# Kernel optimization log

Measured on AMD Instinct MI355X. Metric: run time of the kernel, lower is better.

## Reference

```python
import math
import jax, jax.numpy as jnp
from jax import lax
import numpy as np

D_MODEL = 1024
BATCH = 8
SEQ = 4096
DEPTH = 4

CTX_LEN = 256
GRID_W = 64
HEAD_DIM = 64
A_HEADS = 8
A_KV_HEADS = 2
A_GROUP = A_HEADS // A_KV_HEADS
A_WINDOW = 128
A_BLOCK = 128
B_HEADS = 4
NA_ROWS = 8
NA_COLS = 16
NA_QCOLS = 16
C_HEADS = 4
C_Q_RANK = 256
C_KV_RANK = 128
C_NOPE = 64
C_ROPE = 32
C_V = 64
C_BLOCK = 128
MIX_WIDTH = A_HEADS * HEAD_DIM + B_HEADS * HEAD_DIM + C_HEADS * C_V
IN_WIDTHS = (A_HEADS * HEAD_DIM, A_KV_HEADS * HEAD_DIM, A_KV_HEADS * HEAD_DIM,
             B_HEADS * HEAD_DIM, B_HEADS * HEAD_DIM, B_HEADS * HEAD_DIM,
             C_Q_RANK, C_KV_RANK, C_ROPE)
IN_WIDTH = (A_HEADS + 2 * A_KV_HEADS + 3 * B_HEADS) * HEAD_DIM + C_Q_RANK + C_KV_RANK + C_ROPE
D_FF = 4 * D_MODEL
N_MOD = 6
ROPE_BASE = 10000.0
EPS = 1e-6
NEG_INF = -1e30


def rmsnorm(x, g):
    xf = x.astype(jnp.float32)
    y = xf * lax.rsqrt(jnp.mean(jnp.square(xf), axis=-1, keepdims=True) + EPS)
    return (y * g.astype(jnp.float32)).astype(x.dtype)


def modulate(h, shift, scale):
    return h * (1 + scale) + shift


def split_cols(p):
    outs, off = [], 0
    for w in IN_WIDTHS:
        outs.append(p[..., off:off + w])
        off += w
    return outs


def split_heads(t, h):
    return t.reshape(*t.shape[:-1], h, t.shape[-1] // h)


def rope_1d(x, pos):
    half = x.shape[-1] // 2
    freqs = ROPE_BASE ** (-jnp.arange(half, dtype=jnp.float32) / half)
    ang = pos.astype(jnp.float32)[:, None] * freqs
    cos = jnp.cos(ang)[:, None, :].astype(x.dtype)
    sin = jnp.sin(ang)[:, None, :].astype(x.dtype)
    x1, x2 = x[..., :half], x[..., half:]
    return jnp.concatenate([x1 * cos - x2 * sin, x1 * sin + x2 * cos], axis=-1)


def axial_rope(x, row, col):
    n = x.shape[-1] // 2
    return jnp.concatenate([rope_1d(x[..., :n], row), rope_1d(x[..., n:], col)], axis=-1)


def joint_softmax(parts, sink=None):
    parts = [p.astype(jnp.float32) for p in parts]
    m = parts[0].max(axis=-1, keepdims=True)
    for p in parts[1:]:
        m = jnp.maximum(m, p.max(axis=-1, keepdims=True))
    if sink is not None:
        sink = sink.astype(jnp.float32)
        m = jnp.maximum(m, sink)
    exps = [jnp.exp(p - m) for p in parts]
    denom = exps[0].sum(axis=-1, keepdims=True)
    for e in exps[1:]:
        denom = denom + e.sum(axis=-1, keepdims=True)
    if sink is not None:
        denom = denom + jnp.exp(sink - m)
    return [e / denom for e in exps]


def dense_attention(q, k, v, sink=None):
    scale = q.shape[-1] ** -0.5
    s = jnp.einsum('bqhd,bkhd->bhqk', q, k) * scale
    (p,) = joint_softmax([s], None if sink is None else sink[:, None, None])
    return jnp.einsum('bhqk,bkhd->bqhd', p.astype(v.dtype), v)


def windowed_gqa(q, k, v, k_ctx, v_ctx, sink):
    B, S, _, d = q.shape
    nb = S // A_BLOCK
    qb = q.reshape(B, nb, A_BLOCK, A_KV_HEADS, A_GROUP, d)
    pad = ((0, 0), (A_BLOCK, A_BLOCK), (0, 0), (0, 0))

    def band(t):
        tb = jnp.pad(t, pad).reshape(B, nb + 2, A_BLOCK, A_KV_HEADS, d)
        return jnp.concatenate([tb[:, :-2], tb[:, 1:-1], tb[:, 2:]], axis=2)

    kb, vb = band(k), band(v)
    qi = np.arange(A_BLOCK)[:, None]
    ks = np.arange(3 * A_BLOCK)[None, :]
    rel = ks - A_BLOCK - qi
    kpos = (np.arange(nb)[:, None, None] - 1) * A_BLOCK + ks[None]
    mask = (np.abs(rel)[None] <= A_WINDOW) & (kpos >= 0) & (kpos < S)
    scale = d ** -0.5
    s_loc = jnp.einsum('bnqkgd,bnskd->bnkgqs', qb, kb) * scale
    s_loc = jnp.where(mask[None, :, None, None], s_loc.astype(jnp.float32), NEG_INF)
    s_ctx = jnp.einsum('bnqkgd,bckd->bnkgqc', qb, k_ctx) * scale
    p_loc, p_ctx = joint_softmax([s_loc, s_ctx], sink.reshape(A_KV_HEADS, A_GROUP)[:, :, None, None])
    o = (jnp.einsum('bnkgqs,bnskd->bnqkgd', p_loc.astype(v.dtype), vb)
         + jnp.einsum('bnkgqc,bckd->bnqkgd', p_ctx.astype(v.dtype), v_ctx))
    return o.reshape(B, S, A_HEADS * d)


def na_layout(rows):
    kr, kc = min(NA_ROWS, rows), NA_COLS
    qr, qc = math.gcd(rows, NA_ROWS), NA_QCOLS
    krb, kcb = min(qr - 1 + kr, rows), min(qc - 1 + kc, GRID_W)
    nrb, ncb = rows // qr, GRID_W // qc
    q_r = np.arange(nrb)[:, None] * qr + np.arange(qr)[None, :]
    q_c = np.arange(ncb)[:, None] * qc + np.arange(qc)[None, :]
    w_r = np.clip(q_r - kr // 2, 0, rows - kr)
    w_c = np.clip(q_c - kc // 2, 0, GRID_W - kc)
    k_r = np.minimum(w_r[:, 0], rows - krb)[:, None] + np.arange(krb)[None, :]
    k_c = np.minimum(w_c[:, 0], GRID_W - kcb)[:, None] + np.arange(kcb)[None, :]
    qr6 = q_r[:, None, :, None, None, None]
    qc6 = q_c[None, :, None, :, None, None]
    wr6 = w_r[:, None, :, None, None, None]
    wc6 = w_c[None, :, None, :, None, None]
    kr6 = k_r[:, None, None, None, :, None]
    kc6 = k_c[None, :, None, None, None, :]
    shape6 = (nrb, ncb, qr, qc, krb, kcb)

    def flat(a):
        return np.broadcast_to(a, shape6).reshape(nrb, ncb, qr * qc, krb * kcb)

    mask = flat((kr6 >= wr6) & (kr6 < wr6 + kr) & (kc6 >= wc6) & (kc6 < wc6 + kc))
    d_r = flat(np.clip(kr6 - qr6, 1 - NA_ROWS, NA_ROWS - 1) + NA_ROWS - 1)
    d_c = flat(np.clip(kc6 - qc6, 1 - NA_COLS, NA_COLS - 1) + NA_COLS - 1)
    key_tok = (k_r[:, None, :, None] * GRID_W + k_c[None, :, None, :]).reshape(nrb, ncb, krb * kcb)
    return qr, qc, nrb, ncb, mask, d_r, d_c, key_tok


def neighbourhood_attention(q, k, v, k_ctx, v_ctx, rpb):
    B, S, H, d = q.shape
    rows = S // GRID_W
    qr, qc, nrb, ncb, mask, d_r, d_c, key_tok = na_layout(rows)
    qb = q.reshape(B, nrb, qr, ncb, qc, H, d).transpose(0, 1, 3, 2, 4, 5, 6).reshape(B, nrb, ncb, qr * qc, H, d)
    kg = k[:, key_tok]
    vg = v[:, key_tok]
    scale = d ** -0.5
    bias = rpb[:, d_r, d_c].transpose(1, 2, 0, 3, 4)
    s_loc = jnp.einsum('bijqhd,bijkhd->bijhqk', qb, kg) * scale
    s_loc = jnp.where(mask[:, :, None], s_loc.astype(jnp.float32) + bias.astype(jnp.float32), NEG_INF)
    s_ctx = jnp.einsum('bijqhd,bchd->bijhqc', qb, k_ctx) * scale
    p_loc, p_ctx = joint_softmax([s_loc, s_ctx])
    o = (jnp.einsum('bijhqk,bijkhd->bijqhd', p_loc.astype(v.dtype), vg)
         + jnp.einsum('bijhqc,bchd->bijqhd', p_ctx.astype(v.dtype), v_ctx))
    o = o.reshape(B, nrb, ncb, qr, qc, H, d).transpose(0, 1, 3, 2, 4, 5, 6)
    return o.reshape(B, S, H * d)


def mla_q(cq, g, w_uq):
    q = split_heads(rmsnorm(cq, g) @ w_uq, C_HEADS)
    return q[..., :C_NOPE], q[..., C_NOPE:]


def mla_kv(ckv, g, w_ukv):
    kv = split_heads(rmsnorm(ckv, g) @ w_ukv, C_HEADS)
    return kv[..., :C_NOPE], kv[..., C_NOPE:]


def mla_latent(q_nope, q_rope, k_nope, k_rope, v, kn_ctx, kr_ctx, v_ctx):
    B, S, H, _ = q_nope.shape
    kn_all = jnp.concatenate([k_nope, kn_ctx], axis=1)
    kr_all = jnp.concatenate([k_rope, kr_ctx], axis=1)
    v_all = jnp.concatenate([v, v_ctx], axis=1)
    scale = (C_NOPE + C_ROPE) ** -0.5
    nb = S // C_BLOCK

    def block(args):
        qn, qp = args
        s = jnp.einsum('bqhd,bkhd->bhqk', qn, kn_all) + jnp.einsum('bqhr,bkr->bhqk', qp, kr_all)
        (p,) = joint_softmax([s * scale])
        return jnp.einsum('bhqk,bkhd->bqhd', p.astype(v_all.dtype), v_all)

    def to_blocks(t):
        return jnp.moveaxis(t.reshape(B, nb, C_BLOCK, *t.shape[2:]), 1, 0)

    o = lax.map(block, (to_blocks(q_nope), to_blocks(q_rope)))
    return jnp.moveaxis(o, 0, 1).reshape(B, S, H * C_V)


def sq_relu_mlp(h, w1, w2):
    return jnp.square(jax.nn.relu(h @ w1)) @ w2


def setup_inputs(seed: int = 0) -> dict:
    key = jax.random.key(seed)
    ks = jax.random.split(key, 19)

    def nrm(k, shape, s):
        return jax.random.normal(k, shape, jnp.float32) * s

    def gain(k, shape):
        return 1.0 + 0.1 * jax.random.normal(k, shape, jnp.float32)

    return {
        'x': nrm(ks[0], (BATCH, SEQ, D_MODEL), 1.0),
        'c': nrm(ks[1], (BATCH, D_MODEL), 1.0),
        'ctx': nrm(ks[2], (BATCH, CTX_LEN, D_MODEL), 1.0),
        'c_ctx': nrm(ks[3], (D_MODEL,), 1.0),
        'w_ada': nrm(ks[4], (DEPTH, D_MODEL, N_MOD * D_MODEL), 0.5 * D_MODEL ** -0.5),
        'b_ada': nrm(ks[5], (DEPTH, N_MOD * D_MODEL), 0.02),
        'norm1_g': gain(ks[6], (DEPTH, D_MODEL)),
        'norm2_g': gain(ks[7], (DEPTH, D_MODEL)),
        'w_in': nrm(ks[8], (DEPTH, D_MODEL, IN_WIDTH), D_MODEL ** -0.5),
        'attn_sink': nrm(ks[9], (DEPTH, A_HEADS), 0.5),
        'na_rpb': nrm(ks[10], (DEPTH, B_HEADS, 2 * NA_ROWS - 1, 2 * NA_COLS - 1), 0.2),
        'mla_q_norm_g': gain(ks[11], (DEPTH, C_Q_RANK)),
        'mla_w_uq': nrm(ks[12], (DEPTH, C_Q_RANK, C_HEADS * (C_NOPE + C_ROPE)), C_Q_RANK ** -0.5),
        'mla_kv_norm_g': gain(ks[13], (DEPTH, C_KV_RANK)),
        'mla_w_ukv': nrm(ks[14], (DEPTH, C_KV_RANK, C_HEADS * (C_NOPE + C_V)), C_KV_RANK ** -0.5),
        'w_out': nrm(ks[15], (DEPTH, MIX_WIDTH, D_MODEL), MIX_WIDTH ** -0.5),
        'w_mlp_in': nrm(ks[16], (DEPTH, D_MODEL, D_FF), D_MODEL ** -0.5),
        'w_mlp_out': nrm(ks[17], (DEPTH, D_FF, D_MODEL), D_FF ** -0.5),
        'final_norm_g': gain(ks[18], (D_MODEL,)),
    }


def reference(x, c, ctx, c_ctx, w_ada, b_ada, norm1_g, norm2_g, w_in, attn_sink, na_rpb,
              mla_q_norm_g, mla_w_uq, mla_kv_norm_g, mla_w_ukv, w_out, w_mlp_in, w_mlp_out,
              final_norm_g):
    B, S, _ = x.shape
    C = ctx.shape[1]
    tok = jnp.arange(S)
    row, col = tok // GRID_W, tok % GRID_W
    silu_c = jax.nn.silu(c)
    silu_cc = jax.nn.silu(c_ctx)
    for l in range(DEPTH):
        last = l == DEPTH - 1
        mod_x = jnp.split((silu_c @ w_ada[l] + b_ada[l])[:, None, :], N_MOD, axis=-1)
        mod_c = jnp.split(silu_cc @ w_ada[l] + b_ada[l], N_MOD, axis=-1)

        hx = modulate(rmsnorm(x, norm1_g[l]), mod_x[0], mod_x[1])
        hc = modulate(rmsnorm(ctx, norm1_g[l]), mod_c[0], mod_c[1])
        xa_q, xa_k, xa_v, xb_q, xb_k, xb_v, xc_q, xc_kv, xc_kr = split_cols(hx @ w_in[l])
        ca_q, ca_k, ca_v, cb_q, cb_k, cb_v, cc_q, cc_kv, cc_kr = split_cols(hc @ w_in[l])

# ... rest of the reference not shown
```

## Files before the change

### kernel.hip

```cpp
#include <hip/hip_runtime.h>
#include <hip/hip_cooperative_groups.h>
#include <cstdio>
#include <cstdint>
namespace cg = cooperative_groups;
namespace pg8 {
#define PG8_LAS __attribute__((address_space(3)))
typedef unsigned short bf16_t;
typedef short bf16x8 __attribute__((ext_vector_type(8)));
typedef float f32x4 __attribute__((ext_vector_type(4)));
typedef unsigned u32x4 __attribute__((ext_vector_type(4)));
constexpr int BM = 256, BK = 64, HALF = 128, HTB = HALF * BK * 2  , STAGE_BYTES = 8 * HTB, NXCD = 8, WGM = 8;

__host__ __device__ __forceinline__ int lds_byte(int r, int c) { const int st = (r >> 4) * 2 + (c >> 5), rr = r & 15, cc = c & 31, ob = rr * 64 + cc * 2; return st * 1024 + (ob ^ (((ob >> 9) & 1) << 5)); }
__host__ __device__ __forceinline__ void stage_rc(int b, int& R, int& C) { const int st = b / 1024, sb = b % 1024, swz = sb ^ (((sb >> 9) & 1) << 5); R = (st >> 1) * 16 + swz / 64; C = (st & 1) * 32 + (swz % 64) / 2; }
__host__ __device__ __forceinline__ int perm32(int rho) { const int n = rho >> 4, i = rho & 15; return 8 * (i >> 2) + 4 * n + (i & 3); }

struct Unit { int pm, pn; };
struct Gemm { const bf16_t* A; const bf16_t* Bt; int M, N, K; };

struct StaticOrder {
    int nM, nN, nwg, G, c;
    __host__ __device__ void init(int M, int N, int G_, int c_) { nM = M / BM; nN = N / BM; nwg = nM * nN; G = G_; c = c_; }
    __host__ __device__ bool next(int i, Unit& u) const {
        const long L = (long)i * G + c; if (L >= nwg) return false;
// ... 152 lines not shown
constexpr float LOG2E = 1.4426950408889634f;
constexpr float C2A = 0.125f * LOG2E;
constexpr float C2C = 0.10206207261596575f * LOG2E;
constexpr float EPSN = 1e-6f;
constexpr int NTHR = 512;

constexpr size_t MiB = (size_t)1 << 20;
constexpr size_t WS_TAB = 0;
constexpr size_t WS_BAR = 65536;
constexpr size_t WS_MODS = 1 * MiB;
constexpr size_t WS_SSQ = 2 * MiB;
constexpr size_t WS_XC = 4 * MiB;
constexpr size_t WS_W = 12 * MiB;
constexpr size_t WL_IN = 0, WL_OUT = 4 * MiB, WL_W1 = 6 * MiB, WL_W2 = 14 * MiB, WL_UQ = 22 * MiB, WL_UKV = 22 * MiB + 256 * 1024, WL_STRIDE = 22 * MiB + 512 * 1024;
constexpr size_t WS_HN = 102 * MiB;
constexpr size_t WS_H1 = 170 * MiB;
constexpr size_t WS_PROJ = 170 * MiB;
constexpr size_t WS_CQ = 272 * MiB;
constexpr size_t WS_CKV = 289 * MiB;
constexpr size_t WS_QM = 298 * MiB;
constexpr size_t WS_KVM = 324 * MiB;
constexpr size_t WS_KRR = 358 * MiB;
constexpr size_t WS_MIX = 362 * MiB;
constexpr size_t WS_END = 442 * MiB;
constexpr int LDS_BYTES = 131072 + 256;

DI unsigned cvtpk(float lo, float hi) { f32x2_t v = {lo, hi}; bf16x2_t b = __builtin_convertvector(v, bf16x2_t); return __builtin_bit_cast(unsigned, b); }
DI void st4bf(bf16* p, f32x4 v) { u32x2 w; w.x = cvtpk(v[0], v[1]); w.y = cvtpk(v[2], v[3]); *(u32x2*)p = w; }
DI float wave_sum(float v) {
#pragma unroll
    for (int o = 1; o < 64; o <<= 1) v += __shfl_xor(v, o);
    return v;
}
DI float fexp2(float x) { return __builtin_amdgcn_exp2f(x); }
#define LDS_WAIT() asm volatile("s_waitcnt lgkmcnt(0)" ::: "memory")

DI f32x4 rope8(f32x4 v, const float* tab  , int fq) {
    const int i0 = 4 * (fq & 1);
    const f32x4 cs = *(const f32x4*)(tab + i0), sn = *(const f32x4*)(tab + 8 + i0);
    f32x4 o;
#pragma unroll
    for (int j = 0; j < 4; ++j) { const float pr = __shfl_xor(v[j], 32); o[j] = (fq < 2) ? v[j] * cs[j] - pr * sn[j] : pr * sn[j] + v[j] * cs[j]; }
    return o;
}

struct EpiInProj {
    static constexpr bool PERM = false, AFTER_DRAIN = false;
    bf16 *proj, *cqb, *ckvb, *krr; float *ssq_q, *ssq_kv; const float *tabA, *tabC;
    DI void operator()(const f32x4 (&acc)[2][2][4][2], const pg8::Unit& u, int wr, int wc, int fr, int fq) const {
        const int pn = u.pn; const bool isx = u.pm < 128;
#pragma unroll
        for (int ai = 0; ai < 2; ++ai)
#pragma unroll
            for (int m = 0; m < 4; ++m) {
                int row = u.pm * 256 + ai * 128 + wr * 64 + m * 16 + fr;
                asm volatile("" : "+v"(row) :: "memory");
                const int tok = row & 4095, prow = tok >> 6, pcol = tok & 63;
                if (pn < 6) {
                    const bool anyrope = isx && pn <= 2;
                    f32x4 cs = {1.f, 1.f, 1.f, 1.f}, sn = {0.f, 0.f, 0.f, 0.f};
                    if (anyrope) { const int pos = (wc & 1) ? pcol : prow; cs = *(const f32x4*)(tabA + pos * 32 + 4 * fq); sn = *(const f32x4*)(tabA + pos * 32 + 16 + 4 * fq); }
#pragma unroll
                    for (int bj = 0; bj < 2; ++bj) {
                        f32x4 v0 = acc[ai][bj][m][0], v1 = acc[ai][bj][m][1];
                        if (anyrope && (pn < 2 || bj == 0)) { const f32x4 a = v0 * cs - v1 * sn, b = v0 * sn + v1 * cs; v0 = a; v1 = b; }
                        if (pn < 2 || pn == 3) { v0 *= C2A; v1 *= C2A; }
                        bf16* p = proj + (size_t)row * PJS + pn * 256 + bj * 128 + wc * 32 + 4 * fq;
                        st4bf(p, v0); st4bf(p + 16, v1);
                    }
                } else if (pn == 6) {
                    float s = 0.f;
#pragma unroll
                    for (int bj = 0; bj < 2; ++bj) {
                        const f32x4 v0 = acc[ai][bj][m][0], v1 = acc[ai][bj][m][1];
                        s += (v0[0] * v0[0] + v0[1] * v0[1]) + (v0[2] * v0[2] + v0[3] * v0[3]) + (v1[0] * v1[0] + v1[1] * v1[1]) + (v1[2] * v1[2] + v1[3] * v1[3]);
                        bf16* p = cqb + (size_t)row * 256 + bj * 128 + wc * 32 + 4 * fq;
                        st4bf(p, v0); st4bf(p + 16, v1);
                    }
                    s += __shfl_xor(s, 16); s += __shfl_xor(s, 32);
                    if (fq == 0) atomicAdd(ssq_q + row, s);
                } else {
                    {
                        const f32x4 v0 = acc[ai][0][m][0], v1 = acc[ai][0][m][1];
                        float s = (v0[0] * v0[0] + v0[1] * v0[1]) + (v0[2] * v0[2] + v0[3] * v0[3]) + (v1[0] * v1[0] + v1[1] * v1[1]) + (v1[2] * v1[2] + v1[3] * v1[3]);
                        bf16* p = ckvb + (size_t)row * 128 + wc * 32 + 4 * fq;
                        st4bf(p, v0); st4bf(p + 16, v1);
                        s += __shfl_xor(s, 16); s += __shfl_xor(s, 32);
                        if (fq == 0) atomicAdd(ssq_kv + row, s);
                    }
                    if (wc == 0) {
                        f32x4 v0 = acc[ai][1][m][0], v1 = acc[ai][1][m][1];
                        if (isx) { v0 = rope8(v0, tabC + prow * 16, fq); v1 = rope8(v1, tabC + pcol * 16, fq); }
                        bf16* p = krr + (size_t)row * 32 + 4 * fq;
                        st4bf(p, v0); st4bf(p + 16, v1);
                    }
                }
            }
    }
};

struct EpiUQ {
    static constexpr bool PERM = false, AFTER_DRAIN = false;
    bf16* qm; const float* ssq_q; const float* tabC;
    DI void operator()(const f32x4 (&acc)[2][2][4][2], const pg8::Unit& u, int wr, int wc, int fr, int fq) const {
        const int pn = u.pn; const bool isx = u.pm < 128;
#pragma unroll
        for (int ai = 0; ai < 2; ++ai)
#pragma unroll
            for (int m = 0; m < 4; ++m) {
                int row = u.pm * 256 + ai * 128 + wr * 64 + m * 16 + fr;
                asm volatile("" : "+v"(row) :: "memory");
                const int tok = row & 4095, prow = tok >> 6, pcol = tok & 63;
                const float rs = rsqrtf(ssq_q[row] * (1.0f / 256.0f) + EPSN) * C2C;
#pragma unroll
// ... 16 lines not shown
    static constexpr bool PERM = false, AFTER_DRAIN = false;
    bf16* kvm; const float* ssq_kv;
    DI void operator()(const f32x4 (&acc)[2][2][4][2], const pg8::Unit& u, int wr, int wc, int fr, int fq) const {
#pragma unroll
        for (int ai = 0; ai < 2; ++ai)
#pragma unroll
            for (int m = 0; m < 4; ++m) {
                int row = u.pm * 256 + ai * 128 + wr * 64 + m * 16 + fr;
                asm volatile("" : "+v"(row) :: "memory");
                const float rs = rsqrtf(ssq_kv[row] * (1.0f / 128.0f) + EPSN);
#pragma unroll
                for (int bj = 0; bj < 2; ++bj)
#pragma unroll
                    for (int n = 0; n < 2; ++n) {
                        const int col0 = u.pn * 256 + bj * 128 + wc * 32 + n * 16;
                        st4bf(kvm + (size_t)row * 512 + col0 + 4 * fq, acc[ai][bj][m][n] * rs);
                    }
            }
    }
};

struct EpiRelu2 {
    static constexpr bool PERM = true, AFTER_DRAIN = false;
    bf16* H;
    DI void operator()(const f32x4 (&acc)[2][2][4][2], const pg8::Unit& u, int wr, int wc, int fr, int fq) const {
        const int row0 = u.pm * 256 + wr * 64 + fr, col0 = u.pn * 256 + wc * 32 + 8 * fq;
#pragma unroll
        for (int ai = 0; ai < 2; ++ai)
#pragma unroll
            for (int m = 0; m < 4; ++m) {
                bf16* rowp = H + (size_t)(row0 + ai * 128 + m * 16) * DFF + col0;
#pragma unroll
                for (int bj = 0; bj < 2; ++bj) {
                    f32x4 v0 = acc[ai][bj][m][0], v1 = acc[ai][bj][m][1];
#pragma unroll
                    for (int j = 0; j < 4; ++j) { const float a = fmaxf(v0[j], 0.f), b = fmaxf(v1[j], 0.f); v0[j] = a * a; v1[j] = b * b; }
                    u32x4 w; w.x = cvtpk(v0[0], v0[1]); w.y = cvtpk(v0[2], v0[3]); w.z = cvtpk(v1[0], v1[1]); w.w = cvtpk(v1[2], v1[3]);
                    *(u32x4*)(rowp + bj * 128) = w;
                }
            }
    }
};

struct EpiResid {
    static constexpr bool PERM = false, AFTER_DRAIN = false;
    const float *srcx, *srcc; float *dstx, *dstc; const float* gate;
    DI void operator()(const f32x4 (&acc)[2][2][4][2], const pg8::Unit& u, int wr, int wc, int fr, int fq) const {
        const bool isx = u.pm < 128; const int mi = isx ? (u.pm >> 4) : 8;
        const int col0 = u.pn * 256 + wc * 32 + 4 * fq;
        f32x4 gv[2][2];
#pragma unroll
        for (int bj = 0; bj < 2; ++bj)
#pragma unroll
            for (int n = 0; n < 2; ++n) gv[bj][n] = *(const f32x4*)(gate + mi * 6144 + col0 + bj * 128 + n * 16);
#pragma unroll
        for (int ai = 0; ai < 2; ++ai)
#pragma unroll
            for (int m = 0; m < 4; ++m) {
                int row = u.pm * 256 + ai * 128 + wr * 64 + m * 16 + fr;
                asm volatile("" : "+v"(row) :: "memory");
                const float* s = isx ? srcx + (size_t)row * DM : srcc + (size_t)(row - MX) * DM;
                float* d = isx ? dstx + (size_t)row * DM : dstc + (size_t)(row - MX) * DM;
#pragma unroll
                for (int bj = 0; bj < 2; ++bj)
#pragma unroll
                    for (int n = 0; n < 2; ++n) { const int off = col0 + bj * 128 + n * 16; *(f32x4*)(d + off) = *(const f32x4*)(s + off) + gv[bj][n] * acc[ai][bj][m][n]; }
            }
    }
};

DI void transpose_item(const float* W, int K, int N, bf16* WT, const float* kscale, LAS float* scr, int item, int lane) {
    const int nblk = N / 32, kb = item / nblk, nb = item % nblk, k0 = 64 * kb, n0 = 32 * nb;
#pragma unroll 8
    for (int i = 0; i < 32; ++i) { const int kk = 2 * i + (lane >> 5); float w = W[(size_t)(k0 + kk) * N + n0 + (lane & 31)]; if (kscale) w *= kscale[k0 + kk]; scr[kk * 33 + (lane & 31)] = w; }
    LDS_WAIT();
    const int c = lane & 7;
#pragma unroll
    for (int j = 0; j < 4; ++j) { const int n = (lane >> 3) + 8 * j; const LAS float* s = scr + (8 * c) * 33 + n;
        u32x4 o; o.x = cvtpk(s[0 * 33], s[1 * 33]); o.y = cvtpk(s[2 * 33], s[3 * 33]); o.z = cvtpk(s[4 * 33], s[5 * 33]); o.w = cvtpk(s[6 * 33], s[7 * 33]);
        *(u32x4*)(WT + (size_t)(n0 + n) * K + k0 + 8 * c) = o; }
    LDS_WAIT();
}

struct Args { const float* in[19]; float* out; unsigned char* ws; int ph_lo, ph_hi; };

DI void prologue(const Args& a, LAS unsigned char* lds, const int tid) {
    const int lane = tid & 63, wave = __builtin_amdgcn_readfirstlane(tid >> 6);
    const int G = gridDim.x, bx = blockIdx.x;
    unsigned char* ws = a.ws;
    {
        LAS float* sl = (LAS float*)lds;
        LAS float* red = (LAS float*)(lds + 36864);
        const float* c = a.in[1]; const float* cc = a.in[3]; const float* w_ada = a.in[4]; const float* b_ada = a.in[5];
        float* mods = (float*)(ws + WS_MODS);
        for (int idx = tid; idx < 9 * 1024; idx += NTHR) { const int mi = idx >> 10, k = idx & 1023; const float v = mi < 8 ? c[mi * 1024 + k] : cc[k]; sl[idx] = v / (1.0f + expf(-v)); }
        __syncthreads();
        for (int item = bx; item < DEPTH * 96; item += G) {
            const int l = item / 96, n0 = (item % 96) * 64, col = tid & 63, kg = wave;
            float acc[9];
#pragma unroll
            for (int mi = 0; mi < 9; ++mi) acc[mi] = 0.f;
            const float* w = w_ada + ((size_t)l * 1024 + kg * 128) * 6144 + n0 + col;
#pragma unroll 4
            for (int k = 0; k < 128; ++k) { const float wv = w[(size_t)k * 6144];
#pragma unroll
                for (int mi = 0; mi < 9; ++mi) acc[mi] += sl[mi * 1024 + kg * 128 + k] * wv; }
#pragma unroll
            for (int mi = 0; mi < 9; ++mi) red[(kg * 9 + mi) * 64 + col] = acc[mi];
            __syncthreads();
            for (int o = tid; o < 576; o += NTHR) { const int mi = o >> 6, cq = o & 63; float s = b_ada[l * 6144 + n0 + cq];
#pragma unroll
                for (int g = 0; g < 8; ++g) s += red[(g * 9 + mi) * 64 + cq];
                mods[(size_t)(l * 9 + mi) * 6144 + n0 + cq] = s; }
            __syncthreads();
        }
    }
    {
        const int gid = bx * NTHR + tid, NG = G * NTHR;
        float* tabA = (float*)(ws + WS_TAB); float* tabC = tabA + 2048;
        if (gid < 1024) { const int pos = gid >> 4, i = gid & 15; const float fr = exp2f(-(float)i * (1.0f / 16.0f) * 13.287712379549449f); const float rev = ((float)pos * fr) * 0.15915494309189535f;
            tabA[pos * 32 + i] = __builtin_amdgcn_cosf(rev); tabA[pos * 32 + 16 + i] = __builtin_amdgcn_sinf(rev); }
        else if (gid < 1536) { const int g = gid - 1024, pos = g >> 3, i = g & 7; const float fr = exp2f(-(float)i * (1.0f / 8.0f) * 13.287712379549449f); const float rev = ((float)pos * fr) * 0.15915494309189535f;
            tabC[pos * 16 + i] = __builtin_amdgcn_cosf(rev); tabC[pos * 16 + 8 + i] = __builtin_amdgcn_sinf(rev); }
        float* ssq = (float*)(ws + WS_SSQ);
        for (int i = gid; i < DEPTH * 2 * MT; i += NG) ssq[i] = 0.f;
        const u32x4 z = {0u, 0u, 0u, 0u};
        for (int i = gid; i < DEPTH * 12288; i += NG) { const int l = i / 12288, r = i % 12288; ((u32x4*)(ws + WS_W + l * WL_STRIDE + WL_IN + (size_t)INW * 1024 * 2))[r] = z; }
        for (int i = gid; i < DEPTH * 4096; i += NG) { const int l = i / 4096, r = i % 4096; ((u32x4*)(ws + WS_W + l * WL_STRIDE + WL_UQ + (size_t)384 * 256 * 2))[r] = z; }
    }
    {
        LAS float* scr = (LAS float*)(lds + wave * 16384);
        const int gw = bx * 8 + wave, NGW = G * 8;
        constexpr int I_IN = 16 * 61, I_OUT = 16 * 32, I_W1 = 16 * 128, I_W2 = 64 * 32, I_UQ = 4 * 12, I_UKV = 2 * 16, I_L = I_IN + I_OUT + I_W1 + I_W2 + I_UQ + I_UKV;
        for (int it = gw; it < DEPTH * I_L; it += NGW) {
            const int l = it / I_L; int r = it % I_L; unsigned char* wb = ws + WS_W + l * WL_STRIDE;
            if (r < I_IN) { transpose_item(a.in[8] + (size_t)l * 1024 * INW, 1024, INW, (bf16*)(wb + WL_IN), nullptr, scr, r, lane); continue; } r -= I_IN;
            if (r < I_OUT) { transpose_item(a.in[15] + (size_t)l * 1024 * 1024, 1024, 1024, (bf16*)(wb + WL_OUT), nullptr, scr, r, lane); continue; } r -= I_OUT;
            if (r < I_W1) { transpose_item(a.in[16] + (size_t)l * 1024 * 4096, 1024, 4096, (bf16*)(wb + WL_W1), nullptr, scr, r, lane); continue; } r -= I_W1;
            if (r < I_W2) { transpose_item(a.in[17] + (size_t)l * 4096 * 1024, 4096, 1024, (bf16*)(wb + WL_W2), nullptr, scr, r, lane); continue; } r -= I_W2;
            if (r < I_UQ) { transpose_item(a.in[12] + (size_t)l * 256 * 384, 256, 384, (bf16*)(wb + WL_UQ), a.in[11] + l * 256, scr, r, lane); continue; } r -= I_UQ;
            transpose_item(a.in[14] + (size_t)l * 128 * 512, 128, 512, (bf16*)(wb + WL_UKV), a.in[13] + l * 128, scr, r, lane);
        }
    }
}

DI void norm_mod_phase(const float* xs, const float* cs, const float* g, const float* mods_l, int kshift, int kscale, bf16* Hn, int nrows, const int tid) {
    const int lane = tid & 63, gw = blockIdx.x * 8 + (tid >> 6), NGW = gridDim.x * 8;
    for (int row = gw; row < nrows; row += NGW) {
        const float* src = row < MX ? xs + (size_t)row * DM : cs + (size_t)(row - MX) * DM;
        const int mi = row < MX ? (row >> 12) : 8;
        const f32x4* xr = (const f32x4*)src + lane;
        f32x4 v[4]; float s = 0.f;
#pragma unroll
        for (int j = 0; j < 4; ++j) { v[j] = xr[64 * j]; s += (v[j][0] * v[j][0] + v[j][1] * v[j][1]) + (v[j][2] * v[j][2] + v[j][3] * v[j][3]); }
        const float r = rsqrtf(wave_sum(s) * (1.0f / DM) + EPSN);
        const float* mrow = mods_l + (size_t)mi * 6144;
#pragma unroll
        for (int j = 0; j < 4; ++j) { const int col = 256 * j + 4 * lane;
            const f32x4 gg = *(const f32x4*)(g + col), sh = *(const f32x4*)(mrow + kshift * 1024 + col), sc = *(const f32x4*)(mrow + kscale * 1024 + col);
            const f32x4 y = (v[j] * r * gg) * (sc + 1.0f) + sh;
            st4bf(Hn + (size_t)row * DM + col, y); }
    }
}
DI void final_norm_phase(float* x, const float* g, const int tid) {
    const int lane = tid & 63, gw = blockIdx.x * 8 + (tid >> 6), NGW = gridDim.x * 8;
    for (int row = gw; row < MX; row += NGW) {
        f32x4* xr = (f32x4*)(x + (size_t)row * DM) + lane;
        f32x4 v[4]; float s = 0.f;
#pragma unroll
        for (int j = 0; j < 4; ++j) { v[j] = xr[64 * j]; s += (v[j][0] * v[j][0] + v[j][1] * v[j][1]) + (v[j][2] * v[j][2] + v[j][3] * v[j][3]); }
        const float r = rsqrtf(wave_sum(s) * (1.0f / DM) + EPSN);
#pragma unroll
        for (int j = 0; j < 4; ++j) { const f32x4 gg = *(const f32x4*)(g + 256 * j + 4 * lane); xr[64 * j] = v[j] * r * gg; }
    }
}

struct AttnP { const bf16 *proj, *qm, *kvm, *krr; bf16* mix; const float* sink; const float* rpb; };
constexpr int A_VS = 144, L_K = 0, L_V = 64 * 208, L_B = L_V + 64 * A_VS;

template <int TYPE> DI int key_row(int t, int j, int b, int nblk, int kr0, int kc0) {
    if (t < 4) return MX + b * 256 + t * 64 + j;
    const int tt = t - 4;
    if (TYPE == 0) return b * 4096 + (nblk - 1) * 128 + tt * 64 + j;
    if (TYPE == 1) { const int tr = tt / 3, tc = tt - 3 * tr; return b * 4096 + (kr0 + 4 * tr + (j >> 4)) * 64 + kc0 + 16 * tc + (j & 15); }
// ... 192 lines not shown
        unsigned nloc = b.st[0], nx = b.st[1];
        if (nloc == 0u) { xcd_barrier_complete(bar, b.x, nloc, nx); b.st[0] = nloc; b.st[1] = nx; }
        const unsigned old = xb_add(&bar[XB_XSUB(b.x)], 1u);
        const unsigned gen = old / nloc;
        if (old + 1u == (gen + 1u) * nloc) {
            __builtin_amdgcn_fence(__ATOMIC_RELEASE, "agent");
            asm volatile("s_waitcnt vmcnt(0)" ::: "memory");
            const unsigned og = xb_add(&bar[XB_TOP], 1u);
            const unsigned tg = og / nx;
            if (og + 1u == (tg + 1u) * nx) xb_add(&bar[XB_TOPGEN], 1u);
            else XB_SPIN(xb_ld(&bar[XB_TOPGEN]) == tg, bar);
            __builtin_amdgcn_fence(__ATOMIC_ACQUIRE, "agent");
            xb_add(&bar[XB_XGEN(b.x)], 1u);
            asm volatile("s_waitcnt vmcnt(0)" ::: "memory");
        } else {
            XB_SPIN(xb_ld(&bar[XB_XGEN(b.x)]) == gen, bar);
            __builtin_amdgcn_fence(__ATOMIC_ACQUIRE, "agent");
            asm volatile("s_waitcnt vmcnt(0)" ::: "memory");
        }
    }
    __syncthreads();
}

constexpr int NPH = 2 + 8 * DEPTH;
__global__ void __launch_bounds__(NTHR) mk_fwd(Args a) {
    extern __shared__ __attribute__((aligned(16))) unsigned char lds_raw[];
    LAS unsigned char* lds = (LAS unsigned char*)lds_raw;
    const int G = gridDim.x, bx = blockIdx.x;
    const int ph_lo = a.ph_lo, ph_hi = a.ph_hi;
    volatile LAS unsigned* bst = (volatile LAS unsigned*)(lds + 131072);
    if (threadIdx.x < 2) bst[threadIdx.x] = 0u;
    __syncthreads();
    XcdBarrier xbar; xbar.bar = (unsigned*)(a.ws + WS_BAR); xbar.x = 0; xbar.st = bst;
    if (!MK_PER_PHASE) xbar = xcd_barrier_post((unsigned*)(a.ws + WS_BAR), bst);

#ifndef MK_DUP
#define MK_DUP 0
#endif
    for (int ph = ph_lo, rep_ = 0; ph < ph_hi;) {
        int tid = threadIdx.x; asm volatile("" : "+v"(tid));
        unsigned char* ws = a.ws; asm volatile("" : "+s"(ws));
        float* mods = (float*)(ws + WS_MODS);
        const float* tabA = (const float*)(ws + WS_TAB); const float* tabC = tabA + 2048;
        float* Xc = (float*)(ws + WS_XC);
        bf16* Hn = (bf16*)(ws + WS_HN); bf16* H1 = (bf16*)(ws + WS_H1);
        bf16* proj = (bf16*)(ws + WS_PROJ); bf16* cqb = (bf16*)(ws + WS_CQ); bf16* ckvb = (bf16*)(ws + WS_CKV);
        bf16* qm = (bf16*)(ws + WS_QM); bf16* kvm = (bf16*)(ws + WS_KVM); bf16* krr = (bf16*)(ws + WS_KRR); bf16* mix = (bf16*)(ws + WS_MIX);

        if (ph == 0) { if (PH_EN(0)) prologue(a, lds, tid); }
        else if (ph == NPH - 1) { if (PH_EN(8)) final_norm_phase(a.out, a.in[18], tid); }
        else {
            const int l = (ph - 1) >> 3, s = (ph - 1) & 7; const bool last = (l == DEPTH - 1);
            unsigned char* wb = ws + WS_W + (size_t)l * WL_STRIDE;
            const float* mods_l = mods + (size_t)l * 9 * 6144;
            float* ssq_q = (float*)(ws + WS_SSQ) + (size_t)l * 2 * MT; float* ssq_kv = ssq_q + MT;
            const float* xsrc = (l == 0) ? a.in[0] : a.out;
            const float* csrc = (l == 0) ? a.in[2] : Xc;
            if (s == 0) { if (PH_EN(1)) norm_mod_phase(xsrc, csrc, a.in[6] + l * DM, mods_l, 0, 1, Hn, MT, tid); }
            else if (s == 1) { if (PH_EN(2)) {
                pg8::Gemm g{Hn, (const bf16*)(wb + WL_IN), MT, 2048, DM}; pg8::StaticOrder S; S.init(MT, 2048, G, bx);
                EpiInProj E{proj, cqb, ckvb, krr, ssq_q, ssq_kv, tabA, tabC};
                pg8::gemm_phase<EpiInProj, pg8::StaticOrder, true, true>(lds, g, S, E, tid); }
            } else if (s == 2) { if (PH_EN(3)) {
                { int Kq = 256; asm volatile("" : "+s"(Kq)); pg8::Gemm g{cqb, (const bf16*)(wb + WL_UQ), MT, 512, Kq}; pg8::StaticOrder S; S.init(MT, 512, G, bx);
                  EpiUQ E{qm, ssq_q, tabC}; pg8::gemm_phase<EpiUQ, pg8::StaticOrder, true, true>(lds, g, S, E, tid); }
                { int Kk = 128; asm volatile("" : "+s"(Kk)); pg8::Gemm g{ckvb, (const bf16*)(wb + WL_UKV), MT, 512, Kk}; pg8::StaticOrder S; S.init(MT, 512, G, (bx + G / 2) % G);
                  EpiUKV E{kvm, ssq_kv}; pg8::gemm_phase<EpiUKV, pg8::StaticOrder, true, true>(lds, g, S, E, tid); } }
            } else if (s == 3) { if (PH_EN(4)) {
                AttnP P{proj, qm, kvm, krr, mix, a.in[9] + l * 8, a.in[10] + l * 4 * 465};
                attn_phase(P, last, lds, tid); }
            } else if (s == 4 || s == 7) { if (PH_EN(5)) {
                const int Mr = last ? MX : MT;
                const bool outp = (s == 4);
                pg8::Gemm g{outp ? mix : H1, (const bf16*)(wb + (outp ? WL_OUT : WL_W2)), Mr, DM, outp ? DM : DFF}; pg8::StaticOrder S; S.init(Mr, DM, G, bx);
                EpiResid E{(outp ? xsrc : a.out), (outp ? csrc : Xc), a.out, Xc, mods_l + (outp ? 2 : 5) * 1024};
                pg8::gemm_phase<EpiResid, pg8::StaticOrder, true, true>(lds, g, S, E, tid); }
            } else if (s == 5) { if (PH_EN(6)) norm_mod_phase(a.out, Xc, a.in[7] + l * DM, mods_l, 3, 4, Hn, last ? MX : MT, tid); }
            else if (PH_EN(7)) {
                const int Mr = last ? MX : MT;
                pg8::Gemm g{Hn, (const bf16*)(wb + WL_W1), Mr, DFF, DM}; pg8::StaticOrder S; S.init(Mr, DFF, G, bx);
                EpiRelu2 E{H1}; pg8::gemm_phase<EpiRelu2, pg8::StaticOrder, true, true>(lds, g, S, E, tid);
            }
        }
        if (MK_DUP != 0 && rep_ == 0 && ph > 0 && ph < NPH - 1 && (((MK_DUP) >> ((ph - 1) & 7)) & 1)) { rep_ = 1; __syncthreads(); continue; }
        rep_ = 0; ++ph;
        if (ph < ph_hi) { if (ph == 1) cg::this_grid().sync(); else xcd_barrier(xbar); }
    }
}

extern "C" void kernel_launch(void* const* d_in, const int* in_sizes, int n_in, void* d_out, int out_size, void* d_ws, size_t ws_size, hipStream_t stream) {
    static int grid = 0;
    if (grid == 0) {
        if (n_in != 19 || ws_size < WS_END) { fprintf(stderr, "kernel_launch: unexpected inputs (n_in %d, ws %zu)\n", n_in, ws_size); grid = -1; return; }
        int dev = 0, cus = 0, per_cu = 0;
        hipGetDevice(&dev); hipDeviceGetAttribute(&cus, hipDeviceAttributeMultiprocessorCount, dev);
        hipFuncSetAttribute((const void*)mk_fwd, hipFuncAttributeMaxDynamicSharedMemorySize, LDS_BYTES);
        hipOccupancyMaxActiveBlocksPerMultiprocessor(&per_cu, (const void*)mk_fwd, NTHR, LDS_BYTES);
        if (per_cu < 1) { fprintf(stderr, "kernel_launch: occupancy query says %d\n", per_cu); per_cu = 1; }
        (void)hipGetLastError();
        grid = cus * 1;
    }
    if (grid < 0) return;
    Args a{};
    for (int i = 0; i < 19; ++i) a.in[i] = (const float*)d_in[i];
    a.out = (float*)d_out; a.ws = (unsigned char*)d_ws;
#if MK_PER_PHASE
    for (int ph = 0; ph < NPH; ++ph) { a.ph_lo = ph; a.ph_hi = ph + 1; hipLaunchKernelGGL(mk_fwd, dim3(grid), dim3(NTHR), LDS_BYTES, stream, a); }
#else
// ... 8 lines not shown
```

Before: 6.406 ms.

## Fold RMSNorm and adaLN shift into GEMM epilogues, removing standalone norm phases

The per-row RMS normalisation and adaLN shift are moved algebraically into the following GEMM epilogues. The shift times the weight becomes a precomputed per-batch bias (new gemv phase), and the row rsqrt is applied to the accumulator using sums of squares gathered in the preceding residual epilogue. The residual epilogue now also writes the scale-modulated bf16 input for the next GEMM. This removes the two norm_mod passes per layer and their grid barriers (phases go from 8 to 6 per layer). In exchange it adds extra atomics, a bias precompute phase, and a change in rounding, because the scaled but unnormalised values are stored in bf16 before the GEMM.

```diff
diff --git a/kernel.hip b/kernel.hip
--- a/kernel.hip
+++ b/kernel.hip
@@ -198,7 +198,10 @@
 constexpr size_t WS_KVM = 324 * MiB;
 constexpr size_t WS_KRR = 358 * MiB;
 constexpr size_t WS_MIX = 362 * MiB;
-constexpr size_t WS_END = 442 * MiB;
+constexpr size_t WS_SSQX = 442 * MiB;
+constexpr size_t WS_BIAS1 = 444 * MiB;
+constexpr size_t WS_BIAS4 = 445 * MiB;
+constexpr size_t WS_END = 446 * MiB;
 constexpr int LDS_BYTES = 131072 + 256;
 
 DI unsigned cvtpk(float lo, float hi) { f32x2_t v = {lo, hi}; bf16x2_t b = __builtin_convertvector(v, bf16x2_t); return __builtin_bit_cast(unsigned, b); }
@@ -222,9 +225,14 @@
 
 struct EpiInProj {
     static constexpr bool PERM = false, AFTER_DRAIN = false;
-    bf16 *proj, *cqb, *ckvb, *krr; float *ssq_q, *ssq_kv; const float *tabA, *tabC;
-    DI void operator()(const f32x4 (&acc)[2][2][4][2], const pg8::Unit& u, int wr, int wc, int fr, int fq) const {
-        const int pn = u.pn; const bool isx = u.pm < 128;
+    bf16 *proj, *cqb, *ckvb, *krr; float *ssq_q, *ssq_kv; const float *tabA, *tabC; const float *ssqx, *bias;
+    DI void operator()(const f32x4 (&acc0)[2][2][4][2], const pg8::Unit& u, int wr, int wc, int fr, int fq) const {
+        const int pn = u.pn; const bool isx = u.pm < 128; const int mi = isx ? (u.pm >> 4) : 8;
+        f32x4 bv[2][2];
+#pragma unroll
+        for (int bj = 0; bj < 2; ++bj)
+#pragma unroll
+            for (int n = 0; n < 2; ++n) bv[bj][n] = *(const f32x4*)(bias + mi * 2048 + pn * 256 + bj * 128 + wc * 32 + n * 16 + 4 * fq);
 #pragma unroll
         for (int ai = 0; ai < 2; ++ai)
 #pragma unroll
@@ -232,13 +240,19 @@
                 int row = u.pm * 256 + ai * 128 + wr * 64 + m * 16 + fr;
                 asm volatile("" : "+v"(row) :: "memory");
                 const int tok = row & 4095, prow = tok >> 6, pcol = tok & 63;
+                const float rsx = rsqrtf(ssqx[row] * (1.0f / 1024.0f) + EPSN);
+                f32x4 acc[2][2];
+#pragma unroll
+                for (int bj = 0; bj < 2; ++bj)
+#pragma unroll
+                    for (int n = 0; n < 2; ++n) acc[bj][n] = acc0[ai][bj][m][n] * rsx + bv[bj][n];
                 if (pn < 6) {
                     const bool anyrope = isx && pn <= 2;
                     f32x4 cs = {1.f, 1.f, 1.f, 1.f}, sn = {0.f, 0.f, 0.f, 0.f};
                     if (anyrope) { const int pos = (wc & 1) ? pcol : prow; cs = *(const f32x4*)(tabA + pos * 32 + 4 * fq); sn = *(const f32x4*)(tabA + pos * 32 + 16 + 4 * fq); }
 #pragma unroll
                     for (int bj = 0; bj < 2; ++bj) {
-                        f32x4 v0 = acc[ai][bj][m][0], v1 = acc[ai][bj][m][1];
+                        f32x4 v0 = acc[bj][0], v1 = acc[bj][1];
                         if (anyrope && (pn < 2 || bj == 0)) { const f32x4 a = v0 * cs - v1 * sn, b = v0 * sn + v1 * cs; v0 = a; v1 = b; }
                         if (pn < 2 || pn == 3) { v0 *= C2A; v1 *= C2A; }
                         bf16* p = proj + (size_t)row * PJS + pn * 256 + bj * 128 + wc * 32 + 4 * fq;
@@ -248,7 +262,7 @@
                     float s = 0.f;
 #pragma unroll
                     for (int bj = 0; bj < 2; ++bj) {
-                        const f32x4 v0 = acc[ai][bj][m][0], v1 = acc[ai][bj][m][1];
+                        const f32x4 v0 = acc[bj][0], v1 = acc[bj][1];
                         s += (v0[0] * v0[0] + v0[1] * v0[1]) + (v0[2] * v0[2] + v0[3] * v0[3]) + (v1[0] * v1[0] + v1[1] * v1[1]) + (v1[2] * v1[2] + v1[3] * v1[3]);
                         bf16* p = cqb + (size_t)row * 256 + bj * 128 + wc * 32 + 4 * fq;
                         st4bf(p, v0); st4bf(p + 16, v1);
@@ -257,7 +271,7 @@
                     if (fq == 0) atomicAdd(ssq_q + row, s);
                 } else {
                     {
-                        const f32x4 v0 = acc[ai][0][m][0], v1 = acc[ai][0][m][1];
+                        const f32x4 v0 = acc[0][0], v1 = acc[0][1];
                         float s = (v0[0] * v0[0] + v0[1] * v0[1]) + (v0[2] * v0[2] + v0[3] * v0[3]) + (v1[0] * v1[0] + v1[1] * v1[1]) + (v1[2] * v1[2] + v1[3] * v1[3]);
                         bf16* p = ckvb + (size_t)row * 128 + wc * 32 + 4 * fq;
                         st4bf(p, v0); st4bf(p + 16, v1);
@@ -265,7 +279,7 @@
                         if (fq == 0) atomicAdd(ssq_kv + row, s);
                     }
                     if (wc == 0) {
-                        f32x4 v0 = acc[ai][1][m][0], v1 = acc[ai][1][m][1];
+                        f32x4 v0 = acc[1][0], v1 = acc[1][1];
                         if (isx) { v0 = rope8(v0, tabC + prow * 16, fq); v1 = rope8(v1, tabC + pcol * 16, fq); }
                         bf16* p = krr + (size_t)row * 32 + 4 * fq;
                         st4bf(p, v0); st4bf(p + 16, v1);
@@ -328,17 +342,25 @@
 
 struct EpiRelu2 {
     static constexpr bool PERM = true, AFTER_DRAIN = false;
-    bf16* H;
+    bf16* H; const float *ssqx, *bias;
     DI void operator()(const f32x4 (&acc)[2][2][4][2], const pg8::Unit& u, int wr, int wc, int fr, int fq) const {
-        const int row0 = u.pm * 256 + wr * 64 + fr, col0 = u.pn * 256 + wc * 32 + 8 * fq;
+        const int col0 = u.pn * 256 + wc * 32 + 8 * fq; const int mi = (u.pm < 128) ? (u.pm >> 4) : 8;
+        f32x4 bv[2][2];
+#pragma unroll
+        for (int bj = 0; bj < 2; ++bj)
+#pragma unroll
+            for (int n = 0; n < 2; ++n) bv[bj][n] = *(const f32x4*)(bias + mi * 4096 + col0 + bj * 128 + 4 * n);
 #pragma unroll
         for (int ai = 0; ai < 2; ++ai)
 #pragma unroll
             for (int m = 0; m < 4; ++m) {
-                bf16* rowp = H + (size_t)(row0 + ai * 128 + m * 16) * DFF + col0;
+                int row = u.pm * 256 + ai * 128 + wr * 64 + m * 16 + fr;
+                asm volatile("" : "+v"(row) :: "memory");
+                const float rsx = rsqrtf(ssqx[row] * (1.0f / 1024.0f) + EPSN);
+                bf16* rowp = H + (size_t)row * DFF + col0;
 #pragma unroll
                 for (int bj = 0; bj < 2; ++bj) {
-                    f32x4 v0 = acc[ai][bj][m][0], v1 = acc[ai][bj][m][1];
+                    f32x4 v0 = acc[ai][bj][m][0] * rsx + bv[bj][0], v1 = acc[ai][bj][m][1] * rsx + bv[bj][1];
 #pragma unroll
                     for (int j = 0; j < 4; ++j) { const float a = fmaxf(v0[j], 0.f), b = fmaxf(v1[j], 0.f); v0[j] = a * a; v1[j] = b * b; }
                     u32x4 w; w.x = cvtpk(v0[0], v0[1]); w.y = cvtpk(v0[2], v0[3]); w.z = cvtpk(v1[0], v1[1]); w.w = cvtpk(v1[2], v1[3]);
@@ -350,15 +372,16 @@
 
 struct EpiResid {
     static constexpr bool PERM = false, AFTER_DRAIN = false;
-    const float *srcx, *srcc; float *dstx, *dstc; const float* gate;
+    const float *srcx, *srcc; float *dstx, *dstc; const float* gate; bf16* xg; float* ssq_out; const float *gn, *scn; int donorm;
     DI void operator()(const f32x4 (&acc)[2][2][4][2], const pg8::Unit& u, int wr, int wc, int fr, int fq) const {
         const bool isx = u.pm < 128; const int mi = isx ? (u.pm >> 4) : 8;
         const int col0 = u.pn * 256 + wc * 32 + 4 * fq;
-        f32x4 gv[2][2];
+        f32x4 gv[2][2], gp[2][2];
 #pragma unroll
         for (int bj = 0; bj < 2; ++bj)
 #pragma unroll
-            for (int n = 0; n < 2; ++n) gv[bj][n] = *(const f32x4*)(gate + mi * 6144 + col0 + bj * 128 + n * 16);
+            for (int n = 0; n < 2; ++n) { const int c = col0 + bj * 128 + n * 16; gv[bj][n] = *(const f32x4*)(gate + mi * 6144 + c);
+                gp[bj][n] = donorm ? *(const f32x4*)(gn + c) * (*(const f32x4*)(scn + mi * 6144 + c) + 1.0f) : (f32x4){0.f, 0.f, 0.f, 0.f}; }
 #pragma unroll
         for (int ai = 0; ai < 2; ++ai)
 #pragma unroll
@@ -367,10 +390,15 @@
                 asm volatile("" : "+v"(row) :: "memory");
                 const float* s = isx ? srcx + (size_t)row * DM : srcc + (size_t)(row - MX) * DM;
                 float* d = isx ? dstx + (size_t)row * DM : dstc + (size_t)(row - MX) * DM;
+                float ss = 0.f;
 #pragma unroll
                 for (int bj = 0; bj < 2; ++bj)
 #pragma unroll
-                    for (int n = 0; n < 2; ++n) { const int off = col0 + bj * 128 + n * 16; *(f32x4*)(d + off) = *(const f32x4*)(s + off) + gv[bj][n] * acc[ai][bj][m][n]; }
+                    for (int n = 0; n < 2; ++n) { const int off = col0 + bj * 128 + n * 16;
+                        const f32x4 xn = *(const f32x4*)(s + off) + gv[bj][n] * acc[ai][bj][m][n];
+                        *(f32x4*)(d + off) = xn;
+                        if (donorm) { ss += (xn[0] * xn[0] + xn[1] * xn[1]) + (xn[2] * xn[2] + xn[3] * xn[3]); st4bf(xg + (size_t)row * DM + off, xn * gp[bj][n]); } }
+                if (donorm) { ss += __shfl_xor(ss, 16); ss += __shfl_xor(ss, 32); if (fq == 0) atomicAdd(ssq_out + row, ss); }
             }
     }
 };
@@ -386,6 +414,28 @@
         u32x4 o; o.x = cvtpk(s[0 * 33], s[1 * 33]); o.y = cvtpk(s[2 * 33], s[3 * 33]); o.z = cvtpk(s[4 * 33], s[5 * 33]); o.w = cvtpk(s[6 * 33], s[7 * 33]);
         *(u32x4*)(WT + (size_t)(n0 + n) * K + k0 + 8 * c) = o; }
     LDS_WAIT();
+}
+
+DI void gemv9_item(const float* W, int ldw, int nvalid, int n0, const LAS float* sl, LAS float* red, const float* addb, float* out, int ldo, const int tid) {
+    const int col = tid & 63, kg = tid >> 6, n = n0 + col;
+    float acc[9];
+#pragma unroll
+    for (int mi = 0; mi < 9; ++mi) acc[mi] = 0.f;
+    if (n < nvalid) {
+        const float* w = W + (size_t)(kg * 128) * ldw + n;
+#pragma unroll 4
+        for (int k = 0; k < 128; ++k) { const float wv = w[(size_t)k * ldw];
+#pragma unroll
+            for (int mi = 0; mi < 9; ++mi) acc[mi] += sl[mi * 1024 + kg * 128 + k] * wv; }
+    }
+#pragma unroll
+    for (int mi = 0; mi < 9; ++mi) red[(kg * 9 + mi) * 64 + col] = acc[mi];
+    __syncthreads();
+    for (int o = tid; o < 576; o += NTHR) { const int mi = o >> 6, cq = o & 63; float sacc = (addb && n0 + cq < nvalid) ? addb[n0 + cq] : 0.f;
+#pragma unroll
+        for (int g = 0; g < 8; ++g) sacc += red[(g * 9 + mi) * 64 + cq];
+        out[(size_t)mi * ldo + n0 + cq] = sacc; }
+    __syncthreads();
 }
 
 struct Args { const float* in[19]; float* out; unsigned char* ws; int ph_lo, ph_hi; };
@@ -402,23 +452,8 @@
         for (int idx = tid; idx < 9 * 1024; idx += NTHR) { const int mi = idx >> 10, k = idx & 1023; const float v = mi < 8 ? c[mi * 1024 + k] : cc[k]; sl[idx] = v / (1.0f + expf(-v)); }
         __syncthreads();
         for (int item = bx; item < DEPTH * 96; item += G) {
-            const int l = item / 96, n0 = (item % 96) * 64, col = tid & 63, kg = wave;
-            float acc[9];
-#pragma unroll
-            for (int mi = 0; mi < 9; ++mi) acc[mi] = 0.f;
-            const float* w = w_ada + ((size_t)l * 1024 + kg * 128) * 6144 + n0 + col;
-#pragma unroll 4
-            for (int k = 0; k < 128; ++k) { const float wv = w[(size_t)k * 6144];
-#pragma unroll
-                for (int mi = 0; mi < 9; ++mi) acc[mi] += sl[mi * 1024 + kg * 128 + k] * wv; }
-#pragma unroll
-            for (int mi = 0; mi < 9; ++mi) red[(kg * 9 + mi) * 64 + col] = acc[mi];
-            __syncthreads();
-            for (int o = tid; o < 576; o += NTHR) { const int mi = o >> 6, cq = o & 63; float s = b_ada[l * 6144 + n0 + cq];
-#pragma unroll
-                for (int g = 0; g < 8; ++g) s += red[(g * 9 + mi) * 64 + cq];
-                mods[(size_t)(l * 9 + mi) * 6144 + n0 + cq] = s; }
-            __syncthreads();
+            const int l = item / 96, n0 = (item % 96) * 64;
+            gemv9_item(w_ada + (size_t)l * 1024 * 6144, 6144, 6144, n0, sl, red, b_ada + l * 6144, mods + (size_t)l * 9 * 6144, 6144, tid);
         }
     }
     {
@@ -430,6 +465,8 @@
             tabC[pos * 16 + i] = __builtin_amdgcn_cosf(rev); tabC[pos * 16 + 8 + i] = __builtin_amdgcn_sinf(rev); }
         float* ssq = (float*)(ws + WS_SSQ);
         for (int i = gid; i < DEPTH * 2 * MT; i += NG) ssq[i] = 0.f;
+        float* ssqx = (float*)(ws + WS_SSQX);
+        for (int i = gid; i < DEPTH * 2 * MT; i += NG) ssqx[i] = 0.f;
         const u32x4 z = {0u, 0u, 0u, 0u};
         for (int i = gid; i < DEPTH * 12288; i += NG) { const int l = i / 12288, r = i % 12288; ((u32x4*)(ws + WS_W + l * WL_STRIDE + WL_IN + (size_t)INW * 1024 * 2))[r] = z; }
         for (int i = gid; i < DEPTH * 4096; i += NG) { const int l = i / 4096, r = i % 4096; ((u32x4*)(ws + WS_W + l * WL_STRIDE + WL_UQ + (size_t)384 * 256 * 2))[r] = z; }
@@ -450,22 +487,40 @@
     }
 }
 
-DI void norm_mod_phase(const float* xs, const float* cs, const float* g, const float* mods_l, int kshift, int kscale, bf16* Hn, int nrows, const int tid) {
-    const int lane = tid & 63, gw = blockIdx.x * 8 + (tid >> 6), NGW = gridDim.x * 8;
-    for (int row = gw; row < nrows; row += NGW) {
-        const float* src = row < MX ? xs + (size_t)row * DM : cs + (size_t)(row - MX) * DM;
-        const int mi = row < MX ? (row >> 12) : 8;
-        const f32x4* xr = (const f32x4*)src + lane;
-        f32x4 v[4]; float s = 0.f;
-#pragma unroll
-        for (int j = 0; j < 4; ++j) { v[j] = xr[64 * j]; s += (v[j][0] * v[j][0] + v[j][1] * v[j][1]) + (v[j][2] * v[j][2] + v[j][3] * v[j][3]); }
-        const float r = rsqrtf(wave_sum(s) * (1.0f / DM) + EPSN);
-        const float* mrow = mods_l + (size_t)mi * 6144;
-#pragma unroll
-        for (int j = 0; j < 4; ++j) { const int col = 256 * j + 4 * lane;
-            const f32x4 gg = *(const f32x4*)(g + col), sh = *(const f32x4*)(mrow + kshift * 1024 + col), sc = *(const f32x4*)(mrow + kscale * 1024 + col);
-            const f32x4 y = (v[j] * r * gg) * (sc + 1.0f) + sh;
-            st4bf(Hn + (size_t)row * DM + col, y); }
+DI void phase1(const Args& a, LAS unsigned char* lds, const int tid) {
+    unsigned char* ws = a.ws;
+    const int G = gridDim.x, bx = blockIdx.x;
+    const float* mods = (const float*)(ws + WS_MODS);
+    {
+        LAS float* sl = (LAS float*)lds; LAS float* red = (LAS float*)(lds + 36864);
+        float* bias1 = (float*)(ws + WS_BIAS1); float* bias4 = (float*)(ws + WS_BIAS4);
+        for (int item = bx; item < DEPTH * 96; item += G) {
+            const int l = item / 96, r = item % 96, which = r < 32 ? 0 : 1, tile = which ? r - 32 : r;
+            const float* mv = mods + (size_t)l * 9 * 6144 + (which ? 3 : 0) * 1024;
+            for (int idx = tid; idx < 9 * 1024; idx += NTHR) sl[idx] = mv[(size_t)(idx >> 10) * 6144 + (idx & 1023)];
+            __syncthreads();
+            if (!which) gemv9_item(a.in[8] + (size_t)l * 1024 * INW, INW, INW, tile * 64, sl, red, nullptr, bias1 + (size_t)l * 9 * 2048, 2048, tid);
+            else gemv9_item(a.in[16] + (size_t)l * 1024 * DFF, DFF, DFF, tile * 64, sl, red, nullptr, bias4 + (size_t)l * 9 * 4096, 4096, tid);
+        }
+    }
+    {
+        const int lane = tid & 63, gw = bx * 8 + (tid >> 6), NGW = G * 8;
+        bf16* Hn = (bf16*)(ws + WS_HN); float* ssqx = (float*)(ws + WS_SSQX); const float* g = a.in[6];
+        for (int row = gw; row < MT; row += NGW) {
+            const float* src = row < MX ? a.in[0] + (size_t)row * DM : a.in[2] + (size_t)(row - MX) * DM;
+            const int mi = row < MX ? (row >> 12) : 8;
+            const f32x4* xr = (const f32x4*)src + lane;
+            f32x4 v[4]; float s = 0.f;
+#pragma unroll
+            for (int j = 0; j < 4; ++j) { v[j] = xr[64 * j]; s += (v[j][0] * v[j][0] + v[j][1] * v[j][1]) + (v[j][2] * v[j][2] + v[j][3] * v[j][3]); }
+            s = wave_sum(s);
+            if (lane == 0) ssqx[row] = s;
+            const float* mrow = mods + (size_t)mi * 6144 + 1024;
+#pragma unroll
+            for (int j = 0; j < 4; ++j) { const int col = 256 * j + 4 * lane;
+                const f32x4 gg = *(const f32x4*)(g + col), sc = *(const f32x4*)(mrow + col);
+                st4bf(Hn + (size_t)row * DM + col, v[j] * (gg * (sc + 1.0f))); }
+        }
     }
 }
 DI void final_norm_phase(float* x, const float* g, const int tid) {
@@ -704,7 +759,7 @@
     __syncthreads();
 }
 
-constexpr int NPH = 2 + 8 * DEPTH;
+constexpr int NPH = 3 + 6 * DEPTH;
 __global__ void __launch_bounds__(NTHR) mk_fwd(Args a) {
     extern __shared__ __attribute__((aligned(16))) unsigned char lds_raw[];
     LAS unsigned char* lds = (LAS unsigned char*)lds_raw;
@@ -716,10 +771,7 @@
     XcdBarrier xbar; xbar.bar = (unsigned*)(a.ws + WS_BAR); xbar.x = 0; xbar.st = bst;
     if (!MK_PER_PHASE) xbar = xcd_barrier_post((unsigned*)(a.ws + WS_BAR), bst);
 
-#ifndef MK_DUP
-#define MK_DUP 0
-#endif
-    for (int ph = ph_lo, rep_ = 0; ph < ph_hi;) {
+    for (int ph = ph_lo; ph < ph_hi;) {
         int tid = threadIdx.x; asm volatile("" : "+v"(tid));
         unsigned char* ws = a.ws; asm volatile("" : "+s"(ws));
         float* mods = (float*)(ws + WS_MODS);
@@ -729,43 +781,45 @@
         bf16* proj = (bf16*)(ws + WS_PROJ); bf16* cqb = (bf16*)(ws + WS_CQ); bf16* ckvb = (bf16*)(ws + WS_CKV);
         bf16* qm = (bf16*)(ws + WS_QM); bf16* kvm = (bf16*)(ws + WS_KVM); bf16* krr = (bf16*)(ws + WS_KRR); bf16* mix = (bf16*)(ws + WS_MIX);
 
-        if (ph == 0) { if (PH_EN(0)) prologue(a, lds, tid); }
-        else if (ph == NPH - 1) { if (PH_EN(8)) final_norm_phase(a.out, a.in[18], tid); }
+        if (ph == 0) prologue(a, lds, tid);
+        else if (ph == 1) phase1(a, lds, tid);
+        else if (ph == NPH - 1) final_norm_phase(a.out, a.in[18], tid);
         else {
-            const int l = (ph - 1) >> 3, s = (ph - 1) & 7; const bool last = (l == DEPTH - 1);
+            const int l = (ph - 2) / 6, s = (ph - 2) - 6 * l; const bool last = (l == DEPTH - 1);
             unsigned char* wb = ws + WS_W + (size_t)l * WL_STRIDE;
             const float* mods_l = mods + (size_t)l * 9 * 6144;
             float* ssq_q = (float*)(ws + WS_SSQ) + (size_t)l * 2 * MT; float* ssq_kv = ssq_q + MT;
+            float* ssqx1 = (float*)(ws + WS_SSQX) + (size_t)l * 2 * MT; float* ssqx2 = ssqx1 + MT;
             const float* xsrc = (l == 0) ? a.in[0] : a.out;
             const float* csrc = (l == 0) ? a.in[2] : Xc;
-            if (s == 0) { if (PH_EN(1)) norm_mod_phase(xsrc, csrc, a.in[6] + l * DM, mods_l, 0, 1, Hn, MT, tid); }
-            else if (s == 1) { if (PH_EN(2)) {
+            if (s == 0) {
                 pg8::Gemm g{Hn, (const bf16*)(wb + WL_IN), MT, 2048, DM}; pg8::StaticOrder S; S.init(MT, 2048, G, bx);
-                EpiInProj E{proj, cqb, ckvb, krr, ssq_q, ssq_kv, tabA, tabC};
-                pg8::gemm_phase<EpiInProj, pg8::StaticOrder, true, true>(lds, g, S, E, tid); }
-            } else if (s == 2) { if (PH_EN(3)) {
+                EpiInProj E{proj, cqb, ckvb, krr, ssq_q, ssq_kv, tabA, tabC, ssqx1, (const float*)(ws + WS_BIAS1) + (size_t)l * 9 * 2048};
+                pg8::gemm_phase<EpiInProj, pg8::StaticOrder, true, true>(lds, g, S, E, tid);
+            } else if (s == 1) {
                 { int Kq = 256; asm volatile("" : "+s"(Kq)); pg8::Gemm g{cqb, (const bf16*)(wb + WL_UQ), MT, 512, Kq}; pg8::StaticOrder S; S.init(MT, 512, G, bx);
                   EpiUQ E{qm, ssq_q, tabC}; pg8::gemm_phase<EpiUQ, pg8::StaticOrder, true, true>(lds, g, S, E, tid); }
                 { int Kk = 128; asm volatile("" : "+s"(Kk)); pg8::Gemm g{ckvb, (const bf16*)(wb + WL_UKV), MT, 512, Kk}; pg8::StaticOrder S; S.init(MT, 512, G, (bx + G / 2) % G);
-                  EpiUKV E{kvm, ssq_kv}; pg8::gemm_phase<EpiUKV, pg8::StaticOrder, true, true>(lds, g, S, E, tid); } }
-            } else if (s == 3) { if (PH_EN(4)) {
+                  EpiUKV E{kvm, ssq_kv}; pg8::gemm_phase<EpiUKV, pg8::StaticOrder, true, true>(lds, g, S, E, tid); }
+            } else if (s == 2) {
                 AttnP P{proj, qm, kvm, krr, mix, a.in[9] + l * 8, a.in[10] + l * 4 * 465};
-                attn_phase(P, last, lds, tid); }
-            } else if (s == 4 || s == 7) { if (PH_EN(5)) {
+                attn_phase(P, last, lds, tid);
+            } else if (s == 3 || s == 5) {
                 const int Mr = last ? MX : MT;
-                const bool outp = (s == 4);
+                const bool outp = (s == 3);
                 pg8::Gemm g{outp ? mix : H1, (const bf16*)(wb + (outp ? WL_OUT : WL_W2)), Mr, DM, outp ? DM : DFF}; pg8::StaticOrder S; S.init(Mr, DM, G, bx);
-                EpiResid E{(outp ? xsrc : a.out), (outp ? csrc : Xc), a.out, Xc, mods_l + (outp ? 2 : 5) * 1024};
-                pg8::gemm_phase<EpiResid, pg8::StaticOrder, true, true>(lds, g, S, E, tid); }
-            } else if (s == 5) { if (PH_EN(6)) norm_mod_phase(a.out, Xc, a.in[7] + l * DM, mods_l, 3, 4, Hn, last ? MX : MT, tid); }
-            else if (PH_EN(7)) {
+                const int ln = outp ? l : l + 1;
+                const float* mods_n = mods + (size_t)(ln < DEPTH ? ln : 0) * 9 * 6144;
+                EpiResid E{(outp ? xsrc : a.out), (outp ? csrc : Xc), a.out, Xc, mods_l + (outp ? 2 : 5) * 1024, Hn,
+                           outp ? ssqx2 : ssqx1 + (size_t)2 * MT, (outp ? a.in[7] : a.in[6]) + (ln < DEPTH ? ln : 0) * DM, mods_n + (outp ? 4 : 1) * 1024, (outp || !last) ? 1 : 0};
+                pg8::gemm_phase<EpiResid, pg8::StaticOrder, true, true>(lds, g, S, E, tid);
+            } else {
                 const int Mr = last ? MX : MT;
                 pg8::Gemm g{Hn, (const bf16*)(wb + WL_W1), Mr, DFF, DM}; pg8::StaticOrder S; S.init(Mr, DFF, G, bx);
-                EpiRelu2 E{H1}; pg8::gemm_phase<EpiRelu2, pg8::StaticOrder, true, true>(lds, g, S, E, tid);
+                EpiRelu2 E{H1, ssqx2, (const float*)(ws + WS_BIAS4) + (size_t)l * 9 * 4096}; pg8::gemm_phase<EpiRelu2, pg8::StaticOrder, true, true>(lds, g, S, E, tid);
             }
         }
-        if (MK_DUP != 0 && rep_ == 0 && ph > 0 && ph < NPH - 1 && (((MK_DUP) >> ((ph - 1) & 7)) & 1)) { rep_ = 1; __syncthreads(); continue; }
-        rep_ = 0; ++ph;
+        ++ph;
         if (ph < ph_hi) { if (ph == 1) cg::this_grid().sync(); else xcd_barrier(xbar); }
     }
 }
```

Result: no change. 6.312 ms (-1.5%).
